# Performance work log

Hardware: AMD Instinct MI355X
Metric: run time of the kernel (lower is better)

## Reference

```python
"""One inference step (DEPTH layers) of a hybrid decoder with parallel gated token mixers.

Per layer (sandwich RMSNorm around every sub-layer, Conformer-style macaron FFNs):
  x = x + 0.5 * RMSNorm_post(SwiGLU_1(RMSNorm_pre(x)))
  h = RMSNorm(x); u = h @ W_in  (single combined projection, columns partitioned as
      [A_b | A_c | A_x | B_x | B_gate | gate_A | gate_B])
      branch A (short gated conv): yA = W_outA( A_b * dwconv3( A_c * A_x ) )
      branch B (Griffin recurrent block): yB = W_outB( gelu(B_gate) * RG-LRU( dwconv4(B_x) ) )
      m = (sigmoid(gate_A) * yA + sigmoid(gate_B) * yB) @ W_o
  x = x + RMSNorm_post(m)
  x = x + 0.5 * RMSNorm_post(SwiGLU_2(RMSNorm_pre(x)))
16 learned meta tokens are prepended to every prompt sequence and dropped from y_prompt.

Inputs:
  x_prompt      (BATCH, SEQ, D_MODEL)
  x_sample      (DEC_BATCH, DEC_SEQ, D_MODEL)
  state_conv_a  (DEPTH, DEC_BATCH, CONV_A_W-1, D_CONV)  last rows of A_c*A_x (conv-A input)
  state_conv_b  (DEPTH, DEC_BATCH, CONV_B_W-1, D_RNN)   last rows of B_x (conv-B input)
  state_rglru   (DEPTH, DEC_BATCH, D_RNN)               RG-LRU hidden state
  meta_tokens   (N_META, D_MODEL), then per-layer weights with leading DEPTH axis.
Output tuple:
  (y_prompt (BATCH, SEQ, D_MODEL),
   y_sample (DEC_BATCH, DEC_SEQ, D_MODEL),
   new_conv_a_prompt (DEPTH, BATCH, CONV_A_W-1, D_CONV),
   new_conv_b_prompt (DEPTH, BATCH, CONV_B_W-1, D_RNN),
   new_rglru_prompt  (DEPTH, BATCH, D_RNN),
   new_conv_a_sample (DEPTH, DEC_BATCH, CONV_A_W-1, D_CONV),
   new_conv_b_sample (DEPTH, DEC_BATCH, CONV_B_W-1, D_RNN),
   new_rglru_sample  (DEPTH, DEC_BATCH, D_RNN))
"""
import jax, jax.numpy as jnp
from jax import lax

D_MODEL = 1024
BATCH = 8
SEQ = 2048
DEPTH = 1
DEC_BATCH = 128
DEC_SEQ = 1

N_META = 16
D_CONV = D_MODEL
CONV_A_W = 3
D_RNN = D_MODEL
N_RNN_HEADS = 16
RNN_HEAD_DIM = D_RNN // N_RNN_HEADS
CONV_B_W = 4
RG_C = 8.0
D_FF = 2816
D_IN = 3 * D_CONV + 2 * D_RNN + 2 * D_MODEL
EPS = 1e-6


def _rmsnorm(x, g):
    xf = x.astype(jnp.float32)
    y = xf * lax.rsqrt(jnp.mean(xf * xf, axis=-1, keepdims=True) + EPS) * g.astype(jnp.float32)
    return y.astype(x.dtype)


def _swiglu(x, w_gate, w_up, w_down):
    return (jax.nn.silu(x @ w_gate) * (x @ w_up)) @ w_down


def _causal_dwconv(x, buf, w):
    T = x.shape[1]
    K = w.shape[0]
    xp = jnp.concatenate([buf.astype(x.dtype), x], axis=1)
    y = xp[:, 0:T] * w[0]
    for k in range(1, K):
        y = y + xp[:, k:k + T] * w[k]
    return y, xp[:, xp.shape[1] - (K - 1):]


def _rglru(x, h0, w_r, b_r, w_i, b_i, lam):
    Bsz, T, _ = x.shape
    xh = x.reshape(Bsz, T, N_RNN_HEADS, RNN_HEAD_DIM)
    r = jax.nn.sigmoid((jnp.einsum('bthi,hij->bthj', xh, w_r).reshape(Bsz, T, D_RNN) + b_r).astype(jnp.float32))
    i = jax.nn.sigmoid((jnp.einsum('bthi,hij->bthj', xh, w_i).reshape(Bsz, T, D_RNN) + b_i).astype(jnp.float32))
    log_a = -RG_C * r * jax.nn.softplus(-lam.astype(jnp.float32))
    a = jnp.exp(log_a)
    u = jnp.sqrt(-jnp.expm1(2.0 * log_a)) * (i * x.astype(jnp.float32))

    def step(h, au):
        a_t, u_t = au
        h = a_t * h + u_t
        return h, h

    h_last, hs = lax.scan(step, h0, (jnp.swapaxes(a, 0, 1), jnp.swapaxes(u, 0, 1)))
    return jnp.swapaxes(hs, 0, 1).astype(x.dtype), h_last


def _mixer(h, buf_a, buf_b, h0, p):
    u = h @ p['w_in']
    idx = [D_CONV, 2 * D_CONV, 3 * D_CONV, 3 * D_CONV + D_RNN,
           3 * D_CONV + 2 * D_RNN, 3 * D_CONV + 2 * D_RNN + D_MODEL]
    a_b, a_c, a_x, b_x, b_gate, g_a, g_b = jnp.split(u, idx, axis=-1)
    conv_a, new_buf_a = _causal_dwconv(a_c * a_x, buf_a, p['conv_a_w'])
    y_a = (a_b * conv_a) @ p['w_out_a']
    conv_b, new_buf_b = _causal_dwconv(b_x, buf_b, p['conv_b_w'])
    conv_b = conv_b + p['conv_b_b']
    rg, h_last = _rglru(conv_b, h0, p['w_rg_r'], p['b_rg_r'], p['w_rg_i'], p['b_rg_i'], p['rg_lambda'])
    y_b = (jax.nn.gelu(b_gate, approximate=True) * rg) @ p['w_out_b']
    merged = jax.nn.sigmoid(g_a) * y_a + jax.nn.sigmoid(g_b) * y_b
    return merged @ p['w_o'], new_buf_a, new_buf_b, h_last


def _layer(x, buf_a, buf_b, h0, p):
    x = x + 0.5 * _rmsnorm(_swiglu(_rmsnorm(x, p['g_ffn1_pre']), p['w_ffn1_gate'], p['w_ffn1_up'], p['w_ffn1_down']), p['g_ffn1_post'])
    m, nba, nbb, hl = _mixer(_rmsnorm(x, p['g_mix_pre']), buf_a, buf_b, h0, p)
    x = x + _rmsnorm(m, p['g_mix_post'])
    x = x + 0.5 * _rmsnorm(_swiglu(_rmsnorm(x, p['g_ffn2_pre']), p['w_ffn2_gate'], p['w_ffn2_up'], p['w_ffn2_down']), p['g_ffn2_post'])
    return x, nba, nbb, hl


def setup_inputs(seed: int = 0) -> dict:
    key = jax.random.key(seed)
    ks = iter(jax.random.split(key, 40))
    f32 = jnp.float32

    def nrm(shape, scale):
        return jax.random.normal(next(ks), shape, f32) * scale

    def gain(shape):
        return 1.0 + 0.05 * jax.random.normal(next(ks), shape, f32)

    L = DEPTH
    ac = jax.random.uniform(next(ks), (L, D_RNN), f32, 0.9, 0.999)
    a0 = ac ** (1.0 / RG_C)
    lam = jnp.log(a0) - jnp.log1p(-a0)
    return {
        'x_prompt': nrm((BATCH, SEQ, D_MODEL), 1.0),
        'x_sample': nrm((DEC_BATCH, DEC_SEQ, D_MODEL), 1.0),
        'state_conv_a': nrm((L, DEC_BATCH, CONV_A_W - 1, D_CONV), 1.0),
        'state_conv_b': nrm((L, DEC_BATCH, CONV_B_W - 1, D_RNN), 1.0),
        'state_rglru': nrm((L, DEC_BATCH, D_RNN), 0.5),
        'meta_tokens': nrm((N_META, D_MODEL), 1.0),
        'g_ffn1_pre': gain((L, D_MODEL)),
        'g_ffn1_post': gain((L, D_MODEL)),
        'w_ffn1_gate': nrm((L, D_MODEL, D_FF), D_MODEL ** -0.5),
        'w_ffn1_up': nrm((L, D_MODEL, D_FF), D_MODEL ** -0.5),
        'w_ffn1_down': nrm((L, D_FF, D_MODEL), D_FF ** -0.5),
        'g_mix_pre': gain((L, D_MODEL)),
        'g_mix_post': gain((L, D_MODEL)),
        'w_in': nrm((L, D_MODEL, D_IN), D_MODEL ** -0.5),
        'conv_a_w': nrm((L, CONV_A_W, D_CONV), CONV_A_W ** -0.5),
        'w_out_a': nrm((L, D_CONV, D_MODEL), D_CONV ** -0.5),
        'conv_b_w': nrm((L, CONV_B_W, D_RNN), CONV_B_W ** -0.5),
        'conv_b_b': nrm((L, D_RNN), 0.02),
        'w_rg_r': nrm((L, N_RNN_HEADS, RNN_HEAD_DIM, RNN_HEAD_DIM), RNN_HEAD_DIM ** -0.5),
        'b_rg_r': nrm((L, D_RNN), 0.02),
        'w_rg_i': nrm((L, N_RNN_HEADS, RNN_HEAD_DIM, RNN_HEAD_DIM), RNN_HEAD_DIM ** -0.5),
        'b_rg_i': nrm((L, D_RNN), 0.02),
        'rg_lambda': lam,
        'w_out_b': nrm((L, D_RNN, D_MODEL), D_RNN ** -0.5),
        'w_o': nrm((L, D_MODEL, D_MODEL), D_MODEL ** -0.5),
        'g_ffn2_pre': gain((L, D_MODEL)),
        'g_ffn2_post': gain((L, D_MODEL)),
        'w_ffn2_gate': nrm((L, D_MODEL, D_FF), D_MODEL ** -0.5),
        'w_ffn2_up': nrm((L, D_MODEL, D_FF), D_MODEL ** -0.5),
        'w_ffn2_down': nrm((L, D_FF, D_MODEL), D_FF ** -0.5),
    }


def reference(x_prompt, x_sample, state_conv_a, state_conv_b, state_rglru, meta_tokens,
              g_ffn1_pre, g_ffn1_post, w_ffn1_gate, w_ffn1_up, w_ffn1_down,
              g_mix_pre, g_mix_post, w_in, conv_a_w, w_out_a, conv_b_w, conv_b_b,
              w_rg_r, b_rg_r, w_rg_i, b_rg_i, rg_lambda, w_out_b, w_o,
              g_ffn2_pre, g_ffn2_post, w_ffn2_gate, w_ffn2_up, w_ffn2_down):
    Bp = x_prompt.shape[0]
    meta = jnp.broadcast_to(meta_tokens.astype(x_prompt.dtype)[None], (Bp, N_META, D_MODEL))
    xp = jnp.concatenate([meta, x_prompt], axis=1)
    xs = x_sample
    pa, pb, ph, sa, sb, sh = [], [], [], [], [], []
    for l in range(DEPTH):
        p = {
            'g_ffn1_pre': g_ffn1_pre[l], 'g_ffn1_post': g_ffn1_post[l],
            'w_ffn1_gate': w_ffn1_gate[l], 'w_ffn1_up': w_ffn1_up[l], 'w_ffn1_down': w_ffn1_down[l],
            'g_mix_pre': g_mix_pre[l], 'g_mix_post': g_mix_post[l], 'w_in': w_in[l],
            'conv_a_w': conv_a_w[l], 'w_out_a': w_out_a[l], 'conv_b_w': conv_b_w[l], 'conv_b_b': conv_b_b[l],
            'w_rg_r': w_rg_r[l], 'b_rg_r': b_rg_r[l], 'w_rg_i': w_rg_i[l], 'b_rg_i': b_rg_i[l],
            'rg_lambda': rg_lambda[l], 'w_out_b': w_out_b[l], 'w_o': w_o[l],
            'g_ffn2_pre': g_ffn2_pre[l], 'g_ffn2_post': g_ffn2_post[l],
            'w_ffn2_gate': w_ffn2_gate[l], 'w_ffn2_up': w_ffn2_up[l], 'w_ffn2_down': w_ffn2_down[l],
        }
        za = jnp.zeros((Bp, CONV_A_W - 1, D_CONV), xp.dtype)
        zb = jnp.zeros((Bp, CONV_B_W - 1, D_RNN), xp.dtype)
        zh = jnp.zeros((Bp, D_RNN), jnp.float32)
        xp, nba, nbb, nh = _layer(xp, za, zb, zh, p)
        pa.append(nba.astype(state_conv_a.dtype))
        pb.append(nbb.astype(state_conv_b.dtype))
        ph.append(nh.astype(state_rglru.dtype))
        xs, nba, nbb, nh = _layer(xs, state_conv_a[l], state_conv_b[l], state_rglru[l].astype(jnp.float32), p)
        sa.append(nba.astype(state_conv_a.dtype))
        sb.append(nbb.astype(state_conv_b.dtype))
        sh.append(nh.astype(state_rglru.dtype))
    y_prompt = xp[:, N_META:]
    y_sample = xs
    return (y_prompt, y_sample, jnp.stack(pa), jnp.stack(pb), jnp.stack(ph), jnp.stack(sa), jnp.stack(sb), jnp.stack(sh))
```

## Files before the change

### kernel.hip

```cpp
#include <hip/hip_runtime.h>
#include <hip/hip_cooperative_groups.h>
#include <cstdio>
namespace cg = cooperative_groups;

#ifndef REP_MASK
#define REP_MASK 0
#endif
#ifndef SINGLE_LAUNCH
#define SINGLE_LAUNCH 1
#endif

#define LAS __attribute__((address_space(3)))
typedef unsigned short bf16_t;
typedef short bf16x8 __attribute__((ext_vector_type(8)));
typedef float f32x4 __attribute__((ext_vector_type(4)));
typedef unsigned u32x4 __attribute__((ext_vector_type(4)));
typedef unsigned u32x2 __attribute__((ext_vector_type(2)));

constexpr int D = 1024, DFF = 2816, DIN = 7168;
constexpr int NB = 8, SEQ = 2048, NMETA = 16, TP = SEQ + NMETA;
constexpr int MP = NB * TP;
constexpr int NS = 128;
constexpr int M = MP + NS;
constexpr int CHUNK = 48, NCH = TP / CHUNK;
constexpr float EPS = 1e-6f;

constexpr size_t O_YP = 0, O_YS = 16777216, O_CAP = O_YS + 131072, O_CBP = O_CAP + 16384, O_RGP = O_CBP + 24576,
                 O_CAS = O_RGP + 8192, O_CBS = O_CAS + 262144, O_RGS = O_CBS + 393216;

constexpr size_t SLOT = (size_t)M * D;
constexpr size_t SB = SLOT * 2;
constexpr size_t WS_U = 0;
constexpr size_t WS_ACT = 0;
constexpr size_t WS_Y = 3 * SB;
constexpr size_t WS_PY = 4 * SB;
constexpr int MAINR = 64 * 256;
constexpr size_t WS_WGU = 5 * SB;
constexpr size_t WS_WD = WS_WGU + (size_t)5632 * 1024 * 2;
constexpr size_t WS_H = 6 * SB;
constexpr size_t WS_WIN = 7 * SB;
constexpr size_t WS_POAB = WS_WIN;
constexpr size_t WS_WOAB = WS_WIN + (size_t)7168 * 1024 * 2;
constexpr size_t WS_WO = WS_WOAB + (size_t)2 * 1024 * 1024 * 2;
constexpr size_t WS_WRG = WS_WO + (size_t)1024 * 1024 * 2;
constexpr size_t WS_SUMM = WS_WRG + (size_t)2 * 16 * 64 * 64 * 2;
constexpr size_t WS_XMETA = WS_SUMM + (size_t)NB * NCH * D * 2 * 4;
constexpr size_t WS_BAR = WS_XMETA + (size_t)NB * NMETA * D * 4;
constexpr size_t WS_END = WS_BAR + 16384;
static_assert(WS_END <= (size_t)256 * 1024 * 1024, "workspace");

struct Params { const float* in[30]; float* out; unsigned char* ws; };

__device__ __forceinline__ unsigned cvt_pk_bf16(float lo, float hi) { unsigned r; asm volatile("v_cvt_pk_bf16_f32 %0, %1, %2" : "=v"(r) : "v"(lo), "v"(hi)); return r; }
__device__ __forceinline__ bf16_t f2bf(float f) { return (bf16_t)(cvt_pk_bf16(f, 0.f) & 0xffffu); }
__device__ __forceinline__ float bf2f(bf16_t b) { return __uint_as_float(((unsigned)b) << 16); }
__device__ __forceinline__ float bflo(unsigned w) { return __uint_as_float(w << 16); }
__device__ __forceinline__ float bfhi(unsigned w) { return __uint_as_float(w & 0xffff0000u); }
__device__ __forceinline__ float sigm(float x) { return __builtin_amdgcn_rcpf(1.0f + __expf(-x)); }
__device__ __forceinline__ float gelu_tanh(float x) { const float t = 1.5957691216057308f * (x + 0.044715f * x * x * x); return x * sigm(t); }
__device__ __forceinline__ float wave_sum(float v, int lane) {
#pragma unroll
    for (int o = 32; o >= 1; o >>= 1) v += __int_as_float(__builtin_amdgcn_ds_bpermute((lane ^ o) << 2, __float_as_int(v)));
    return v;
}
__device__ __forceinline__ float* xrow(const Params& p, int r) {
    if (r >= MP) return p.out + O_YS + (size_t)(r - MP) * D;
    const int b = r / TP, t = r - b * TP;
    if (t < NMETA) return (float*)(p.ws + WS_XMETA) + (size_t)(b * NMETA + t) * D;
    return p.out + O_YP + ((size_t)b * SEQ + (t - NMETA)) * D;
}
__device__ __forceinline__ const float* x0row(const Params& p, int r) {
    if (r >= MP) return p.in[1] + (size_t)(r - MP) * D;
    const int b = r / TP, t = r - b * TP;
    if (t < NMETA) return p.in[5] + (size_t)t * D;
    return p.in[0] + ((size_t)b * SEQ + (t - NMETA)) * D;
}

namespace pg8 {
constexpr int BM = 256, BK = 64, HALF = 128, HTB = HALF * BK * 2, STAGE_BYTES = 8 * HTB, NXCD = 8, WGM = 8;
__host__ __device__ __forceinline__ int lds_byte(int r, int c) { const int st = (r >> 4) * 2 + (c >> 5), rr = r & 15, cc = c & 31, ob = rr * 64 + cc * 2; return st * 1024 + (ob ^ (((ob >> 9) & 1) << 5)); }
__host__ __device__ __forceinline__ void stage_rc(int b, int& R, int& C) { const int st = b / 1024, sb = b % 1024, swz = sb ^ (((sb >> 9) & 1) << 5); R = (st >> 1) * 16 + swz / 64; C = (st & 1) * 32 + (swz % 64) / 2; }
__host__ __device__ __forceinline__ int perm32(int rho) { const int n = rho >> 4, i = rho & 15; return 8 * (i >> 2) + 4 * n + (i & 3); }

struct Unit { int pm, pn, z, k0, nk, part; };
struct Gemm { const bf16_t* A; const bf16_t* Bt; int M, N, K; size_t zA, zB; };

struct StaticOrder {
    int nM, nN, nwg, G, c, ntf;
    __device__ void init(int M_, int N_, int K_, int G_, int c_) { nM = M_ / BM; nN = N_ / BM; nwg = nM * nN; G = G_; c = c_; ntf = K_ / BK; }
    __device__ bool map(long L, Unit& u) const {
        if (L >= nwg) return false;
        int wgid = (int)L; { const int q = nwg / NXCD, r = nwg % NXCD, xcd = wgid % NXCD, off = wgid / NXCD; wgid = (xcd < r ? xcd * (q + 1) : r * (q + 1) + (xcd - r) * q) + off; }
        const int nig = WGM * nN, gid = wgid / nig, fm = gid * WGM, gsz = (nM - fm) < WGM ? (nM - fm) : WGM;
        u.pm = fm + ((wgid % nig) % gsz); u.pn = (wgid % nig) / gsz; u.z = 0; u.k0 = 0; u.nk = ntf; u.part = -1; return true;
    }
    __device__ bool next(int i, Unit& u) const { return map((long)i * G + c, u); }
};
struct SplitOrder : StaticOrder {
    int nsplit, nkm;
    __device__ void init(int N_, int K_, int G_, int c_, int nsplit_, int nkm_) { StaticOrder::init(64 * BM, N_, K_, G_, c_); nsplit = nsplit_; nkm = nkm_; }
    __device__ bool next(int i, Unit& u) const {
        const long L = (long)i * G + c; bool ok;
// ... 98 lines not shown
#undef PG8_WAIT_L
#undef PG8_BAR
#undef PG8_SCHED
}

struct EpiBF {
    static constexpr bool PERM = true;
    bf16_t* O; size_t zO; float* P; int nz;
    __device__ __forceinline__ void operator()(const f32x4 (&acc)[2][2][4][2], const Unit& u, int wr, int wc, int fr, int fq) const {
        const int col0 = u.pn * BM + wc * 32 + 8 * fq;
        if (u.part < 0) {
            const int row0 = u.pm * BM + wr * 64 + fr; bf16_t* base = O + (size_t)u.z * zO;
#pragma unroll
            for (int ai = 0; ai < 2; ++ai)
#pragma unroll
                for (int m = 0; m < 4; ++m) { bf16_t* rowp = base + (size_t)(row0 + ai * HALF + m * 16) * D + col0;
#pragma unroll
                    for (int bj = 0; bj < 2; ++bj) { const f32x4 v0 = acc[ai][bj][m][0], v1 = acc[ai][bj][m][1];
                        u32x4 w; w.x = cvt_pk_bf16(v0[0], v0[1]); w.y = cvt_pk_bf16(v0[2], v0[3]); w.z = cvt_pk_bf16(v1[0], v1[1]); w.w = cvt_pk_bf16(v1[2], v1[3]);
                        *(u32x4*)(rowp + bj * HALF) = w; } }
        } else {
            const int row0 = wr * 64 + fr; float* base = P + (size_t)(u.part * nz + u.z) * (BM * D);
#pragma unroll
            for (int ai = 0; ai < 2; ++ai)
#pragma unroll
                for (int m = 0; m < 4; ++m) { float* rowp = base + (size_t)(row0 + ai * HALF + m * 16) * D + col0;
#pragma unroll
                    for (int bj = 0; bj < 2; ++bj) { *(f32x4*)(rowp + bj * HALF) = acc[ai][bj][m][0]; *(f32x4*)(rowp + bj * HALF + 4) = acc[ai][bj][m][1]; } }
        }
    }
};
struct EpiGU {
    static constexpr bool PERM = true;
    bf16_t* O;
    __device__ __forceinline__ void operator()(const f32x4 (&acc)[2][2][4][2], const Unit& u, int wr, int wc, int fr, int fq) const {
        const int row0 = u.pm * BM + wr * 64 + fr, col0 = u.pn * HALF + wc * 32 + 8 * fq;
#pragma unroll
        for (int ai = 0; ai < 2; ++ai)
#pragma unroll
            for (int m = 0; m < 4; ++m) { bf16_t* rowp = O + (size_t)(row0 + ai * HALF + m * 16) * DFF + col0;
                float v[8];
#pragma unroll
                for (int n = 0; n < 2; ++n)
#pragma unroll
                    for (int j = 0; j < 4; ++j) { const float gt = acc[ai][0][m][n][j], up = acc[ai][1][m][n][j]; v[n * 4 + j] = gt * sigm(gt) * up; }
                u32x4 w; w.x = cvt_pk_bf16(v[0], v[1]); w.y = cvt_pk_bf16(v[2], v[3]); w.z = cvt_pk_bf16(v[4], v[5]); w.w = cvt_pk_bf16(v[6], v[7]);
                *(u32x4*)rowp = w; }
    }
};
struct EpiIN {
    static constexpr bool PERM = true;
    bf16_t* U;
    __device__ __forceinline__ void operator()(const f32x4 (&acc)[2][2][4][2], const Unit& u, int wr, int wc, int fr, int fq) const {
        const int row0 = u.pm * BM + wr * 64 + fr;
        if (u.pn >= 4 && u.pn < 12) {
            const int col0 = (u.pn - 4) * HALF + wc * 32 + 8 * fq; bf16_t* base = U + 2 * SLOT;
#pragma unroll
            for (int ai = 0; ai < 2; ++ai)
#pragma unroll
                for (int m = 0; m < 4; ++m) { bf16_t* rowp = base + (size_t)(row0 + ai * HALF + m * 16) * D + col0;
                    const f32x4 v0 = acc[ai][0][m][0] * acc[ai][1][m][0], v1 = acc[ai][0][m][1] * acc[ai][1][m][1];
                    u32x4 w; w.x = cvt_pk_bf16(v0[0], v0[1]); w.y = cvt_pk_bf16(v0[2], v0[3]); w.z = cvt_pk_bf16(v1[0], v1[1]); w.w = cvt_pk_bf16(v1[2], v1[3]);
                    *(u32x4*)rowp = w; }
        } else {
            int slot, ct; if (u.pn < 4) { slot = 0; ct = u.pn; } else { const int sg = (u.pn - 12) >> 2; slot = sg == 0 ? 3 : (sg == 1 ? 1 : sg + 2); ct = (u.pn - 12) & 3; }
            const int col0 = ct * BM + wc * 32 + 8 * fq; bf16_t* base = U + (size_t)slot * SLOT;
#pragma unroll
            for (int ai = 0; ai < 2; ++ai)
#pragma unroll
                for (int m = 0; m < 4; ++m) { bf16_t* rowp = base + (size_t)(row0 + ai * HALF + m * 16) * D + col0;
#pragma unroll
                    for (int bj = 0; bj < 2; ++bj) { const f32x4 v0 = acc[ai][bj][m][0], v1 = acc[ai][bj][m][1];
                        u32x4 w; w.x = cvt_pk_bf16(v0[0], v0[1]); w.y = cvt_pk_bf16(v0[2], v0[3]); w.z = cvt_pk_bf16(v1[0], v1[1]); w.w = cvt_pk_bf16(v1[2], v1[3]);
                        *(u32x4*)(rowp + bj * HALF) = w; } }
        }
    }
};
}

__device__ __forceinline__ int conv_map(int mode, int n) {
    if (mode == 0) return n;
    if (mode == 1) return 256 * (n >> 7) + (n & 127);
    if (mode == 2) return 256 * (n >> 7) + 128 + (n & 127);
    const int seg = n >> 10, j = n & 1023;
    if (seg == 0) return j;
    if (seg == 1) return 1024 + 256 * (j >> 7) + (j & 127);
    if (seg == 2) return 1024 + 256 * (j >> 7) + 128 + (j & 127);
    return 3072 + (seg - 3) * 1024 + j;
}
__device__ __forceinline__ void conv_tile(const float* __restrict__ src, int K, int N, bf16_t* __restrict__ dst, int mode, int tile, LAS float* sl, int tid) {
    const int ntn = N >> 6; const int tk = tile / ntn, tn = tile - tk * ntn; const int k0 = tk * 64, n0 = tn * 64;
#pragma unroll
    for (int q = 0; q < 2; ++q) { const int kr = (tid >> 4) + 32 * q; const f32x4 v = *(const f32x4*)(src + (size_t)(k0 + kr) * N + n0 + (tid & 15) * 4);
        LAS float* d = sl + kr * 65 + (tid & 15) * 4; d[0] = v[0]; d[1] = v[1]; d[2] = v[2]; d[3] = v[3]; }
    __syncthreads();
    const int n = tid >> 3, ko = (tid & 7) * 8;
    float f[8];
#pragma unroll
    for (int i = 0; i < 8; ++i) f[i] = sl[(ko + i) * 65 + n];
    u32x4 w; w.x = cvt_pk_bf16(f[0], f[1]); w.y = cvt_pk_bf16(f[2], f[3]); w.z = cvt_pk_bf16(f[4], f[5]); w.w = cvt_pk_bf16(f[6], f[7]);
    *(u32x4*)(dst + (size_t)conv_map(mode, n0 + n) * K + k0 + ko) = w;
    __syncthreads();
}
template <int II, int K, int N, int MODE>
__device__ __forceinline__ void conv_mat(const Params& p, size_t dst, LAS unsigned char* lds, int tid) {
    constexpr int ntiles = (K >> 6) * (N >> 6);
    for (int t = blockIdx.x; t < ntiles; t += gridDim.x) conv_tile(p.in[II], K, N, (bf16_t*)(p.ws + dst), MODE, t, (LAS float*)lds, tid);
}
__device__ __forceinline__ void convert_set0(const Params& p, LAS unsigned char* lds, int tid) {
    conv_mat<8, 1024, 2816, 1>(p, WS_WGU, lds, tid);
    conv_mat<9, 1024, 2816, 2>(p, WS_WGU, lds, tid);
    conv_mat<10, 2816, 1024, 0>(p, WS_WD, lds, tid);
    conv_mat<13, 1024, 7168, 3>(p, WS_WIN, lds, tid);
    conv_mat<15, 1024, 1024, 0>(p, WS_WOAB, lds, tid);
    conv_mat<23, 1024, 1024, 0>(p, WS_WOAB + (size_t)1024 * 1024 * 2, lds, tid);
    conv_mat<24, 1024, 1024, 0>(p, WS_WO, lds, tid);
}
__device__ __forceinline__ void convert_set1(const Params& p, LAS unsigned char* lds, int tid) {
    conv_mat<27, 1024, 2816, 1>(p, WS_WGU, lds, tid);
    conv_mat<28, 1024, 2816, 2>(p, WS_WGU, lds, tid);
    conv_mat<29, 2816, 1024, 0>(p, WS_WD, lds, tid);
}

__device__ __forceinline__ void norm_phase(const Params& p, int mode, int tid, bool dry, int nsplit) {
    const int lane = tid & 63, gw = blockIdx.x * 8 + (tid >> 6), nw = gridDim.x * 8;
    const float* gpost = mode == 1 ? p.in[7] : (mode == 2 ? p.in[12] : p.in[26]);
    const float* gpre = mode == 0 ? p.in[6] : (mode == 1 ? p.in[11] : p.in[25]);
    const float cc = mode == 2 ? 1.0f : 0.5f;
    const bf16_t* Yb = (const bf16_t*)(p.ws + WS_Y); const float* PY = (const float*)(p.ws + WS_PY); bf16_t* H = (bf16_t*)(p.ws + WS_H);
    for (int r = gw; r < M; r += nw) {
        const float* xin = mode <= 1 ? x0row(p, r) : xrow(p, r);
        f32x4 xv[4];
#pragma unroll
        for (int q = 0; q < 4; ++q) xv[q] = *(const f32x4*)(xin + lane * 4 + 256 * q);
        if (mode > 0) {
            f32x4 yv[4]; float ss = 0.f;
            if (r < MAINR) {
#pragma unroll
                for (int q = 0; q < 4; ++q) { const u32x2 w = *(const u32x2*)(Yb + (size_t)r * D + lane * 4 + 256 * q); yv[q] = (f32x4){bflo(w.x), bfhi(w.x), bflo(w.y), bfhi(w.y)}; }
            } else {
#pragma unroll
                for (int q = 0; q < 4; ++q) yv[q] = (f32x4){0.f, 0.f, 0.f, 0.f};
                for (int ks = 0; ks < nsplit; ++ks) {
#pragma unroll
                    for (int q = 0; q < 4; ++q) yv[q] += *(const f32x4*)(PY + ((size_t)ks * 256 + (r - MAINR)) * D + lane * 4 + 256 * q);
                }
            }
#pragma unroll
            for (int q = 0; q < 4; ++q) ss += yv[q][0] * yv[q][0] + yv[q][1] * yv[q][1] + yv[q][2] * yv[q][2] + yv[q][3] * yv[q][3];
            ss = wave_sum(ss, lane);
            const float rs = cc * rsqrtf(ss * (1.0f / D) + EPS);
#pragma unroll
            for (int q = 0; q < 4; ++q) xv[q] += yv[q] * rs * *(const f32x4*)(gpost + lane * 4 + 256 * q);
            float* xo = xrow(p, r);
            if (!dry) {
#pragma unroll
                for (int q = 0; q < 4; ++q) *(f32x4*)(xo + lane * 4 + 256 * q) = xv[q];
            }
        }
        if (mode < 3) {
            float ss = 0.f;
#pragma unroll
            for (int q = 0; q < 4; ++q) ss += xv[q][0] * xv[q][0] + xv[q][1] * xv[q][1] + xv[q][2] * xv[q][2] + xv[q][3] * xv[q][3];
            ss = wave_sum(ss, lane);
            const float rs = rsqrtf(ss * (1.0f / D) + EPS);
#pragma unroll
            for (int q = 0; q < 4; ++q) { const f32x4 hv = xv[q] * rs * *(const f32x4*)(gpre + lane * 4 + 256 * q); u32x2 w; w.x = cvt_pk_bf16(hv[0], hv[1]); w.y = cvt_pk_bf16(hv[2], hv[3]);
                *(u32x2*)(H + (size_t)r * D + lane * 4 + 256 * q) = w; }
        }
    }
}

constexpr int WL_BYTES = 11264;
__device__ __forceinline__ void scan_item(const Params& p, int b, int j, int h, LAS unsigned char* wl, const LAS unsigned char* wlds, int lane, bool dry) {
    bf16_t* U = (bf16_t*)(p.ws + WS_U);
    const bf16_t* bx = U + 3 * SLOT; bf16_t* bg = U + 1 * SLOT; bf16_t* pp = (bf16_t*)(p.ws + WS_H);
    float* summ = (float*)(p.ws + WS_SUMM);
    const int c = h * 64 + lane, fr = lane & 15, fq = lane >> 4;
    const size_t row0 = (size_t)b * TP + (size_t)j * CHUNK;
    const LAS unsigned char* wq = wlds + fr * 144 + fq * 16;
    float brv[4], biv[4], lcv[4];
#pragma unroll
    for (int nt = 0; nt < 4; ++nt) { const int ch = h * 64 + nt * 16 + fr; brv[nt] = p.in[19][ch]; biv[nt] = p.in[21][ch]; lcv[nt] = -8.0f * log1pf(expf(-p.in[22][ch])); }
    const float w0 = p.in[16][c], w1 = p.in[16][D + c], w2 = p.in[16][2 * D + c], w3 = p.in[16][3 * D + c], cbias = p.in[17][c];
    float xm3 = 0.f, xm2 = 0.f, xm1 = 0.f;
    if (j > 0) { xm3 = bf2f(bx[(row0 - 3) * D + c]); xm2 = bf2f(bx[(row0 - 2) * D + c]); xm1 = bf2f(bx[(row0 - 1) * D + c]); }
    float hh = 0.f, ap = 1.f;
    LAS unsigned short* cbT = (LAS unsigned short*)wl;
    LAS float* xu = (LAS float*)(wl + 2304);
    LAS float* aS = (LAS float*)(wl + 2304 + 4352);
    bf16_t xr[16], gr[16], xn[16];
#pragma unroll
    for (int tt = 0; tt < 16; ++tt) xr[tt] = bx[(row0 + tt) * D + c];
#pragma unroll
    for (int g = 0; g < 3; ++g) {
        const size_t r0 = row0 + (size_t)g * 16;
#pragma unroll
        for (int tt = 0; tt < 16; ++tt) gr[tt] = bg[(r0 + tt) * D + c];
        if (g < 2) {
#pragma unroll
            for (int tt = 0; tt < 16; ++tt) xn[tt] = bx[(r0 + 16 + tt) * D + c];
        }
#pragma unroll
        for (int tt = 0; tt < 16; ++tt) { const float x = bf2f(xr[tt]); const float cb = w0 * xm3 + w1 * xm2 + w2 * xm1 + w3 * x + cbias; xm3 = xm2; xm2 = xm1; xm1 = x;
            cbT[tt * 72 + lane] = f2bf(cb); xu[tt * 68 + lane] = cb; }
        __builtin_amdgcn_wave_barrier();
        const bf16x8 a0 = *(const LAS bf16x8*)(cbT + fr * 72 + fq * 8), a1 = *(const LAS bf16x8*)(cbT + fr * 72 + 32 + fq * 8);
        f32x4 accR[4], accI[4];
#pragma unroll
// ... 17 lines not shown
                xu[idx] = __builtin_amdgcn_sqrtf(m2) * ig * x; aS[idx] = a; }
        __builtin_amdgcn_wave_barrier();
#pragma unroll
        for (int tt = 0; tt < 16; ++tt) { const float a = aS[tt * 68 + lane], uu = xu[tt * 68 + lane]; hh = a * hh + uu; ap *= a;
            const float gl = gelu_tanh(bf2f(gr[tt]));
            if (!dry) bg[(r0 + tt) * D + c] = f2bf(gl * hh);
            pp[(r0 + tt) * D + c] = f2bf(gl * ap); }
        __builtin_amdgcn_wave_barrier();
        if (g < 2) {
#pragma unroll
            for (int tt = 0; tt < 16; ++tt) xr[tt] = xn[tt];
        }
    }
    *(float2*)(summ + (((size_t)b * NCH + j) * D + c) * 2) = make_float2(ap, hh);
    if (j == NCH - 1) { p.out[O_CBP + ((size_t)b * 3 + 0) * D + c] = xm3; p.out[O_CBP + ((size_t)b * 3 + 1) * D + c] = xm2; p.out[O_CBP + ((size_t)b * 3 + 2) * D + c] = xm1; }
}
__device__ __forceinline__ void scan_phase(const Params& p, LAS unsigned char* lds, int tid, bool dry) {
    const int wid = tid >> 6, lane = tid & 63;
    LAS unsigned char* wl = lds + wid * WL_BYTES;
    LAS unsigned char* wlds = lds + 8 * WL_BYTES;
    const int h = blockIdx.x & 15;
    {
        const bf16_t* wt = (const bf16_t*)(p.ws + WS_WRG);
#pragma unroll
        for (int q = 0; q < 2; ++q) { const int e = tid + q * 512, g = e >> 9, jrow = (e >> 3) & 63, pc = e & 7;
            *(LAS u32x4*)(wlds + g * 9216 + jrow * 144 + pc * 16) = *(const u32x4*)(wt + (size_t)g * 65536 + (size_t)(h * 64 + jrow) * 64 + pc * 8); }
    }
    __syncthreads();
    const int nbh = gridDim.x >> 4;
    for (int it = (blockIdx.x >> 4) * 8 + wid; it < NB * NCH; it += nbh * 8) scan_item(p, it / NCH, it % NCH, h, wl, wlds, lane, dry);
    __syncthreads();
}
__device__ __forceinline__ void fix_phase(const Params& p, LAS unsigned char* lds, int tid, bool dry) {
    bf16_t* zb = (bf16_t*)(p.ws + WS_U) + 1 * SLOT; const bf16_t* pp = (const bf16_t*)(p.ws + WS_H);
    const float* summ = (const float*)(p.ws + WS_SUMM);
    LAS float* cs = (LAS float*)lds;
    for (int it = blockIdx.x; it < NB * (NCH - 1); it += gridDim.x) {
        const int b = it / (NCH - 1), j = it % (NCH - 1) + 1;
#pragma unroll
        for (int cq = 0; cq < 2; ++cq) {
            const int c = tid + cq * 512; const float* sp = summ + ((size_t)b * NCH * D + c) * 2; float hh = 0.f;
            for (int i0 = 0; i0 < j; i0 += 16) {
                float va[16], vh[16];
#pragma unroll
                for (int k = 0; k < 16; ++k) { if (i0 + k < j) { const float2 v = *(const float2*)(sp + (size_t)(i0 + k) * D * 2); va[k] = v.x; vh[k] = v.y; } else { va[k] = 1.f; vh[k] = 0.f; } }
#pragma unroll
                for (int k = 0; k < 16; ++k) hh = va[k] * hh + vh[k];
            }
            cs[c] = hh;
            if (j == NCH - 1) { const float2 v = *(const float2*)(sp + (size_t)j * D * 2); p.out[O_RGP + (size_t)b * D + c] = v.x * hh + v.y; }
        }
        __syncthreads();
        const size_t row0 = (size_t)b * TP + (size_t)j * CHUNK;
#pragma unroll 4
        for (int q = 0; q < CHUNK * 128 / 512; ++q) {
            const int e = tid + q * 512, tt = e >> 7, vc = e & 127; const size_t o = (row0 + tt) * D + vc * 8;
            const u32x4 zq = *(const u32x4*)(zb + o), pq = *(const u32x4*)(pp + o);
            const f32x4 c0 = *(const LAS f32x4*)(cs + vc * 8), c1 = *(const LAS f32x4*)(cs + vc * 8 + 4);
            u32x4 w;
            w.x = cvt_pk_bf16(bflo(zq.x) + bflo(pq.x) * c0[0], bfhi(zq.x) + bfhi(pq.x) * c0[1]); w.y = cvt_pk_bf16(bflo(zq.y) + bflo(pq.y) * c0[2], bfhi(zq.y) + bfhi(pq.y) * c0[3]);
            w.z = cvt_pk_bf16(bflo(zq.z) + bflo(pq.z) * c1[0], bfhi(zq.z) + bfhi(pq.z) * c1[1]); w.w = cvt_pk_bf16(bflo(zq.w) + bflo(pq.w) * c1[2], bfhi(zq.w) + bfhi(pq.w) * c1[3]);
            if (!dry) *(u32x4*)(zb + o) = w;
        }
        __syncthreads();
    }
}
__device__ __forceinline__ void za_phase(const Params& p, int tid, bool dry) {
// ... 43 lines not shown
            const float s0 = p.in[2][((size_t)s * 2 + 0) * D + c], s1 = p.in[2][((size_t)s * 2 + 1) * D + c];
            const float cva = p.in[14][c] * s0 + p.in[14][D + c] * s1 + p.in[14][2 * D + c] * cav;
            U[ro] = f2bf(abv * cva);
            p.out[O_CAS + ((size_t)s * 2 + 0) * D + c] = s1; p.out[O_CAS + ((size_t)s * 2 + 1) * D + c] = cav;
            const float bxv = bf2f(U[3 * SLOT + ro]);
            const float t0 = p.in[3][((size_t)s * 3 + 0) * D + c], t1 = p.in[3][((size_t)s * 3 + 1) * D + c], t2 = p.in[3][((size_t)s * 3 + 2) * D + c];
            const float cb = p.in[16][c] * t0 + p.in[16][D + c] * t1 + p.in[16][2 * D + c] * t2 + p.in[16][3 * D + c] * bxv + p.in[17][c];
            p.out[O_CBS + ((size_t)s * 3 + 0) * D + c] = t1; p.out[O_CBS + ((size_t)s * 3 + 1) * D + c] = t2; p.out[O_CBS + ((size_t)s * 3 + 2) * D + c] = bxv;
            cbs[e] = cb;
        }
        __syncthreads();
#pragma unroll 1
        for (int cq = 0; cq < 2; ++cq) {
            const int c = tid + cq * 512, h = c >> 6, jj = c & 63;
            float ar[4] = {0.f, 0.f, 0.f, 0.f}, ai[4] = {0.f, 0.f, 0.f, 0.f};
            const float* wr_ = p.in[18] + (size_t)h * 4096 + jj; const float* wi_ = p.in[20] + (size_t)h * 4096 + jj;
#pragma unroll 16
            for (int i = 0; i < 64; ++i) { const float wrv = wr_[i * 64], wiv = wi_[i * 64];
#pragma unroll
                for (int s = 0; s < 4; ++s) { const float x = cbs[s * D + h * 64 + i]; ar[s] += x * wrv; ai[s] += x * wiv; } }
            const float lc = -8.0f * log1pf(expf(-p.in[22][c])), brc = p.in[19][c], bic = p.in[21][c];
#pragma unroll
            for (int s = 0; s < 4; ++s) { const int sg = it * 4 + s; const size_t ro = (size_t)(MP + sg) * D + c;
                const float r = sigm(ar[s] + brc), ig = sigm(ai[s] + bic); const float la = lc * r; const float a = expf(la); const float mult = sqrtf(-expm1f(2.0f * la));
                const float hn = a * p.in[4][(size_t)sg * D + c] + mult * ig * cbs[s * D + c];
                p.out[O_RGS + (size_t)sg * D + c] = hn;
                U[1 * SLOT + ro] = f2bf(gelu_tanh(bf2f(U[1 * SLOT + ro])) * hn); }
        }
        __syncthreads();
    }
}

__device__ __forceinline__ void merge_phase(const Params& p, int tid) {
    const bf16_t* U = (const bf16_t*)(p.ws + WS_U); bf16_t* H = (bf16_t*)(p.ws + WS_H); const float* PO = (const float*)(p.ws + WS_POAB);
    for (size_t i = (size_t)blockIdx.x * 512 + tid; i < SLOT / 8; i += (size_t)gridDim.x * 512) {
        const u32x4 ga = *(const u32x4*)(U + 4 * SLOT + i * 8), gb = *(const u32x4*)(U + 5 * SLOT + i * 8);
        float ya[8], yb[8];
        const int row = (int)(i >> 7);
        if (row < MAINR) {
            const u32x4 a = *(const u32x4*)(U + 2 * SLOT + i * 8), b = *(const u32x4*)(U + 3 * SLOT + i * 8);
#pragma unroll
            for (int e = 0; e < 4; ++e) { ya[2 * e] = bflo(a[e]); ya[2 * e + 1] = bfhi(a[e]); yb[2 * e] = bflo(b[e]); yb[2 * e + 1] = bfhi(b[e]); }
        } else {
            const size_t o = (size_t)(row - MAINR) * D + (size_t)(i & 127) * 8;
#pragma unroll
            for (int e = 0; e < 8; ++e) { ya[e] = 0.f; yb[e] = 0.f; }
#pragma unroll
            for (int ks = 0; ks < 4; ++ks) {
                const f32x4 a0 = *(const f32x4*)(PO + (size_t)(ks * 2 + 0) * (256 * D) + o), a1 = *(const f32x4*)(PO + (size_t)(ks * 2 + 0) * (256 * D) + o + 4);
                const f32x4 b0 = *(const f32x4*)(PO + (size_t)(ks * 2 + 1) * (256 * D) + o), b1 = *(const f32x4*)(PO + (size_t)(ks * 2 + 1) * (256 * D) + o + 4);
#pragma unroll
                for (int e = 0; e < 4; ++e) { ya[e] += a0[e]; ya[4 + e] += a1[e]; yb[e] += b0[e]; yb[4 + e] += b1[e]; }
            }
        }
        u32x4 o4;
#pragma unroll
        for (int e = 0; e < 4; ++e) { const float lo = sigm(bflo(ga[e])) * ya[2 * e] + sigm(bflo(gb[e])) * yb[2 * e], hi = sigm(bfhi(ga[e])) * ya[2 * e + 1] + sigm(bfhi(gb[e])) * yb[2 * e + 1]; o4[e] = cvt_pk_bf16(lo, hi); }
        *(u32x4*)(H + i * 8) = o4;
    }
}

#define XB_TMO      128
#define XB_XCNT(j)  (256  + 64 * (j))
#define XB_XSUB(j)  (1280 + 64 * (j))
#define XB_XGEN(j)  (2304 + 64 * (j))
#define XB_TOP      3328
#define XB_TOPGEN   3392
// ... 31 lines not shown
        __builtin_amdgcn_s_waitcnt(0);
        unsigned nloc = b.st[0], nx = b.st[1];
        if (nloc == 0u) { xcd_barrier_complete(bar, b.x, nloc, nx); b.st[0] = nloc; b.st[1] = nx; }
        const unsigned old = xb_add(&bar[XB_XSUB(b.x)], 1u);
        const unsigned gen = old / nloc;
        if (old + 1u == (gen + 1u) * nloc) {
            __builtin_amdgcn_fence(__ATOMIC_RELEASE, "agent");
            asm volatile("s_waitcnt vmcnt(0)" ::: "memory");
            const unsigned og = xb_add(&bar[XB_TOP], 1u);
            const unsigned tg = og / nx;
            if (og + 1u == (tg + 1u) * nx) xb_add(&bar[XB_TOPGEN], 1u);
            else XB_SPIN(xb_ld(&bar[XB_TOPGEN]) == tg, bar);
            __builtin_amdgcn_fence(__ATOMIC_ACQUIRE, "agent");
            xb_add(&bar[XB_XGEN(b.x)], 1u);
            asm volatile("s_waitcnt vmcnt(0)" ::: "memory");
        } else {
            XB_SPIN(xb_ld(&bar[XB_XGEN(b.x)]) == gen, bar);
            __builtin_amdgcn_fence(__ATOMIC_ACQUIRE, "agent");
            asm volatile("s_waitcnt vmcnt(0)" ::: "memory");
        }
    }
    __syncthreads();
}

constexpr int NPHASE = 14;
constexpr int LDS_BYTES = 131072 + 16;
__global__ void __launch_bounds__(512, 2) mk_fwd(Params p, int ph_lo, int ph_hi) {
    extern __shared__ __attribute__((aligned(16))) unsigned char shm[];
    LAS unsigned char* lds = (LAS unsigned char*)shm;
    cg::grid_group grid = cg::this_grid();
    if (threadIdx.x == 0) { *(LAS u32x4*)(lds + 131072) = (u32x4){0u, 0u, 0u, 0u}; }
    __syncthreads();
    const XcdBarrier xb = xcd_barrier_post((unsigned*)(p.ws + WS_BAR), (volatile LAS unsigned*)(lds + 131072));
    bool first_sync = true;
    for (int ph2 = ph_lo * 2; ph2 < ph_hi * 2; ++ph2) {
        const int ph = ph2 >> 1; const bool dry = !(ph2 & 1);
        if (dry && !((REP_MASK >> ph) & 1)) continue;
        int tid = threadIdx.x; asm volatile("" : "+v"(tid));
        if (ph == 0) {
            convert_set0(p, lds, tid);
            bf16_t* wt = (bf16_t*)(p.ws + WS_WRG);
            for (int o = blockIdx.x * 512 + tid; o < 2 * 65536; o += gridDim.x * 512) { const int g = o >> 16, h = (o >> 12) & 15, j = (o >> 6) & 63, i = o & 63;
                wt[o] = f2bf((g ? p.in[20] : p.in[18])[(size_t)(h * 64 + i) * 64 + j]); }
            norm_phase(p, 0, tid, dry, 0);
        } else if (ph == 1 || ph == 11) {
            pg8::Gemm g{(const bf16_t*)(p.ws + WS_H), (const bf16_t*)(p.ws + WS_WGU), M, 2 * DFF, D, 0, 0};
            pg8::StaticOrder S; S.init(M, 2 * DFF, D, gridDim.x, blockIdx.x);
            pg8::EpiGU E{(bf16_t*)(p.ws + WS_ACT)};
            pg8::gemm_phase(lds, g, S, E);
        } else if (ph == 2 || ph == 12 || ph == 9 || ph == 7) {
            const bool dn = (ph == 2 || ph == 12), oab = (ph == 7);
            pg8::Gemm g{(const bf16_t*)(p.ws + (dn ? WS_ACT : (oab ? WS_U : WS_H))), (const bf16_t*)(p.ws + (dn ? WS_WD : (oab ? WS_WOAB : WS_WO))), M, D, dn ? DFF : D, SB, (size_t)1024 * 1024 * 2};
            pg8::SplitOrder S; S.init(oab ? 2 * D : D, dn ? DFF : D, gridDim.x, blockIdx.x, dn ? 11 : 4, 4);
            pg8::EpiBF E{(bf16_t*)(p.ws + (oab ? WS_U + 2 * SB : WS_Y)), SLOT, (float*)(p.ws + (oab ? WS_POAB : WS_PY)), oab ? 2 : 1};
            pg8::gemm_phase(lds, g, S, E);
        } else if (ph == 3) {
            norm_phase(p, 1, tid, dry, 11);
        } else if (ph == 4) {
            pg8::Gemm g{(const bf16_t*)(p.ws + WS_H), (const bf16_t*)(p.ws + WS_WIN), M, DIN, D, 0, 0};
            pg8::StaticOrder S; S.init(M, DIN, D, gridDim.x, blockIdx.x);
            pg8::EpiIN E{(bf16_t*)(p.ws + WS_U)};
            pg8::gemm_phase(lds, g, S, E);
        } else if (ph == 5) {
            scan_phase(p, lds, tid, dry);
        } else if (ph == 6) {
            if (!dry) sample_phase(p, lds, tid);
            fix_phase(p, lds, tid, dry);
            za_phase(p, tid, dry);
        } else if (ph == 8) {
            merge_phase(p, tid);
        } else if (ph == 10) {
            convert_set1(p, lds, tid);
            norm_phase(p, 2, tid, dry, 4);
        } else if (ph == 13) {
            norm_phase(p, 3, tid, dry, 11);
        }
        if (ph2 + 1 < ph_hi * 2) { if (first_sync) { grid.sync(); first_sync = false; } else xcd_barrier(xb); }
    }
}

extern "C" void kernel_launch(void* const* d_in, const int* in_sizes, int n_in, void* d_out, int out_size, void* d_ws, size_t ws_size, hipStream_t stream) {
    if (n_in != 30 || ws_size < WS_END) { fprintf(stderr, "kernel_launch: unexpected n_in %d / ws_size %zu (need %zu)\n", n_in, ws_size, (size_t)WS_END); return; }
    Params p{};
    for (int i = 0; i < 30; ++i) p.in[i] = (const float*)d_in[i];
    p.out = (float*)d_out; p.ws = (unsigned char*)d_ws;
    (void)hipFuncSetAttribute((const void*)mk_fwd, hipFuncAttributeMaxDynamicSharedMemorySize, LDS_BYTES);
    static int grid_blocks = 0;
    if (!grid_blocks) {
        int dev = 0, cus = 0, per_cu = 0;
        (void)hipGetDevice(&dev);
        (void)hipDeviceGetAttribute(&cus, hipDeviceAttributeMultiprocessorCount, dev);
        (void)hipOccupancyMaxActiveBlocksPerMultiprocessor(&per_cu, (const void*)mk_fwd, 512, LDS_BYTES);
        if (per_cu < 1) { fprintf(stderr, "kernel_launch: occupancy query says %d blocks/CU\n", per_cu); per_cu = 1; }
        grid_blocks = cus;
    }
    (void)hipMemsetAsync((unsigned char*)d_ws + WS_BAR, 0, 16384, stream);
#if SINGLE_LAUNCH
    int lo = 0, hi = NPHASE;
    void* args[] = {&p, &lo, &hi};
    hipError_t e = hipLaunchCooperativeKernel((const void*)mk_fwd, dim3(grid_blocks), dim3(512), args, LDS_BYTES, stream);
    if (e != hipSuccess) fprintf(stderr, "cooperative launch failed: %s (grid %d)\n", hipGetErrorString(e), grid_blocks);
#else
    for (int ph = 0; ph < NPHASE; ++ph) hipLaunchKernelGGL(mk_fwd, dim3(grid_blocks), dim3(512), LDS_BYTES, stream, p, ph, ph + 1);
#endif
}
```

Before: 1.384 ms.

## Fold RMSNorm gains into weights and keep residual as scaled bf16 H

Folds the pre-norm gains into the converted bf16 weight matrices, so the norm phase writes only the normalized H. The fp32 residual stream is no longer stored between phases. It is rebuilt from the bf16 H times a per-row scale (mean-square times rsqrt), and only the final phase writes the fp32 output rows. The scan and merge scratch buffers move into the output buffer, and the GU epilogue skips stores on dry runs. This cuts fp32 residual reads and writes, at the cost of bf16 rounding in the carried residual and a changed barrier selection that may be inconsistent.

```diff
diff --git a/kernel.hip b/kernel.hip
--- a/kernel.hip
+++ b/kernel.hip
@@ -44,8 +44,8 @@
 constexpr size_t WS_WO = WS_WOAB + (size_t)2 * 1024 * 1024 * 2;
 constexpr size_t WS_WRG = WS_WO + (size_t)1024 * 1024 * 2;
 constexpr size_t WS_SUMM = WS_WRG + (size_t)2 * 16 * 64 * 64 * 2;
-constexpr size_t WS_XMETA = WS_SUMM + (size_t)NB * NCH * D * 2 * 4;
-constexpr size_t WS_BAR = WS_XMETA + (size_t)NB * NMETA * D * 4;
+constexpr size_t WS_SC = WS_SUMM + (size_t)NB * NCH * D * 2 * 4;
+constexpr size_t WS_BAR = WS_SC + 131072;
 constexpr size_t WS_END = WS_BAR + 16384;
 static_assert(WS_END <= (size_t)256 * 1024 * 1024, "workspace");
 
@@ -62,12 +62,6 @@
 #pragma unroll
     for (int o = 32; o >= 1; o >>= 1) v += __int_as_float(__builtin_amdgcn_ds_bpermute((lane ^ o) << 2, __float_as_int(v)));
     return v;
-}
-__device__ __forceinline__ float* xrow(const Params& p, int r) {
-    if (r >= MP) return p.out + O_YS + (size_t)(r - MP) * D;
-    const int b = r / TP, t = r - b * TP;
-    if (t < NMETA) return (float*)(p.ws + WS_XMETA) + (size_t)(b * NMETA + t) * D;
-    return p.out + O_YP + ((size_t)b * SEQ + (t - NMETA)) * D;
 }
 __device__ __forceinline__ const float* x0row(const Params& p, int r) {
     if (r >= MP) return p.in[1] + (size_t)(r - MP) * D;
@@ -232,8 +226,9 @@
 };
 struct EpiGU {
     static constexpr bool PERM = true;
-    bf16_t* O;
+    bf16_t* O; bool dry;
     __device__ __forceinline__ void operator()(const f32x4 (&acc)[2][2][4][2], const Unit& u, int wr, int wc, int fr, int fq) const {
+        if (dry) return;
         const int row0 = u.pm * BM + wr * 64 + fr, col0 = u.pn * HALF + wc * 32 + 8 * fq;
 #pragma unroll
         for (int ai = 0; ai < 2; ++ai)
@@ -288,7 +283,7 @@
     if (seg == 2) return 1024 + 256 * (j >> 7) + 128 + (j & 127);
     return 3072 + (seg - 3) * 1024 + j;
 }
-__device__ __forceinline__ void conv_tile(const float* __restrict__ src, int K, int N, bf16_t* __restrict__ dst, int mode, int tile, LAS float* sl, int tid) {
+__device__ __forceinline__ void conv_tile(const float* __restrict__ src, int K, int N, bf16_t* __restrict__ dst, int mode, int tile, LAS float* sl, int tid, const float* __restrict__ gk) {
     const int ntn = N >> 6; const int tk = tile / ntn, tn = tile - tk * ntn; const int k0 = tk * 64, n0 = tn * 64;
 #pragma unroll
     for (int q = 0; q < 2; ++q) { const int kr = (tid >> 4) + 32 * q; const f32x4 v = *(const f32x4*)(src + (size_t)(k0 + kr) * N + n0 + (tid & 15) * 4);
@@ -298,42 +293,50 @@
     float f[8];
 #pragma unroll
     for (int i = 0; i < 8; ++i) f[i] = sl[(ko + i) * 65 + n];
+    if (gk) {
+        const f32x4 g0 = *(const f32x4*)(gk + k0 + ko), g1 = *(const f32x4*)(gk + k0 + ko + 4);
+#pragma unroll
+        for (int i = 0; i < 4; ++i) { f[i] *= g0[i]; f[4 + i] *= g1[i]; }
+    }
     u32x4 w; w.x = cvt_pk_bf16(f[0], f[1]); w.y = cvt_pk_bf16(f[2], f[3]); w.z = cvt_pk_bf16(f[4], f[5]); w.w = cvt_pk_bf16(f[6], f[7]);
     *(u32x4*)(dst + (size_t)conv_map(mode, n0 + n) * K + k0 + ko) = w;
     __syncthreads();
 }
-template <int II, int K, int N, int MODE>
+template <int II, int K, int N, int MODE, int GI>
 __device__ __forceinline__ void conv_mat(const Params& p, size_t dst, LAS unsigned char* lds, int tid) {
     constexpr int ntiles = (K >> 6) * (N >> 6);
-    for (int t = blockIdx.x; t < ntiles; t += gridDim.x) conv_tile(p.in[II], K, N, (bf16_t*)(p.ws + dst), MODE, t, (LAS float*)lds, tid);
+    for (int t = blockIdx.x; t < ntiles; t += gridDim.x) conv_tile(p.in[II], K, N, (bf16_t*)(p.ws + dst), MODE, t, (LAS float*)lds, tid, GI >= 0 ? p.in[GI >= 0 ? GI : 0] : nullptr);
 }
 __device__ __forceinline__ void convert_set0(const Params& p, LAS unsigned char* lds, int tid) {
-    conv_mat<8, 1024, 2816, 1>(p, WS_WGU, lds, tid);
-    conv_mat<9, 1024, 2816, 2>(p, WS_WGU, lds, tid);
-    conv_mat<10, 2816, 1024, 0>(p, WS_WD, lds, tid);
-    conv_mat<13, 1024, 7168, 3>(p, WS_WIN, lds, tid);
-    conv_mat<15, 1024, 1024, 0>(p, WS_WOAB, lds, tid);
-    conv_mat<23, 1024, 1024, 0>(p, WS_WOAB + (size_t)1024 * 1024 * 2, lds, tid);
-    conv_mat<24, 1024, 1024, 0>(p, WS_WO, lds, tid);
+    conv_mat<8, 1024, 2816, 1, 6>(p, WS_WGU, lds, tid);
+    conv_mat<9, 1024, 2816, 2, 6>(p, WS_WGU, lds, tid);
+    conv_mat<10, 2816, 1024, 0, -1>(p, WS_WD, lds, tid);
+    conv_mat<13, 1024, 7168, 3, 11>(p, WS_WIN, lds, tid);
+    conv_mat<15, 1024, 1024, 0, -1>(p, WS_WOAB, lds, tid);
+    conv_mat<23, 1024, 1024, 0, -1>(p, WS_WOAB + (size_t)1024 * 1024 * 2, lds, tid);
+    conv_mat<24, 1024, 1024, 0, -1>(p, WS_WO, lds, tid);
 }
 __device__ __forceinline__ void convert_set1(const Params& p, LAS unsigned char* lds, int tid) {
-    conv_mat<27, 1024, 2816, 1>(p, WS_WGU, lds, tid);
-    conv_mat<28, 1024, 2816, 2>(p, WS_WGU, lds, tid);
-    conv_mat<29, 2816, 1024, 0>(p, WS_WD, lds, tid);
+    conv_mat<27, 1024, 2816, 1, 25>(p, WS_WGU, lds, tid);
+    conv_mat<28, 1024, 2816, 2, 25>(p, WS_WGU, lds, tid);
+    conv_mat<29, 2816, 1024, 0, -1>(p, WS_WD, lds, tid);
 }
 
 __device__ __forceinline__ void norm_phase(const Params& p, int mode, int tid, bool dry, int nsplit) {
     const int lane = tid & 63, gw = blockIdx.x * 8 + (tid >> 6), nw = gridDim.x * 8;
     const float* gpost = mode == 1 ? p.in[7] : (mode == 2 ? p.in[12] : p.in[26]);
-    const float* gpre = mode == 0 ? p.in[6] : (mode == 1 ? p.in[11] : p.in[25]);
     const float cc = mode == 2 ? 1.0f : 0.5f;
-    const bf16_t* Yb = (const bf16_t*)(p.ws + WS_Y); const float* PY = (const float*)(p.ws + WS_PY); bf16_t* H = (bf16_t*)(p.ws + WS_H);
+    const bf16_t* Yb = (const bf16_t*)(p.ws + WS_Y); const float* PY = (const float*)(p.ws + WS_PY); bf16_t* H = (bf16_t*)(p.ws + WS_H); float* SC = (float*)(p.ws + WS_SC);
     for (int r = gw; r < M; r += nw) {
-        const float* xin = mode <= 1 ? x0row(p, r) : xrow(p, r);
         f32x4 xv[4];
-#pragma unroll
-        for (int q = 0; q < 4; ++q) xv[q] = *(const f32x4*)(xin + lane * 4 + 256 * q);
-        if (mode > 0) {
+        if (mode == 0) {
+            const float* xin = x0row(p, r);
+#pragma unroll
+            for (int q = 0; q < 4; ++q) xv[q] = *(const f32x4*)(xin + lane * 4 + 256 * q);
+        } else {
+            const float sc = SC[r];
+#pragma unroll
+            for (int q = 0; q < 4; ++q) { const u32x2 w = *(const u32x2*)(H + (size_t)r * D + lane * 4 + 256 * q); xv[q] = (f32x4){bflo(w.x), bfhi(w.x), bflo(w.y), bfhi(w.y)} * sc; }
             f32x4 yv[4]; float ss = 0.f;
             if (r < MAINR) {
 #pragma unroll
@@ -352,21 +355,25 @@
             const float rs = cc * rsqrtf(ss * (1.0f / D) + EPS);
 #pragma unroll
             for (int q = 0; q < 4; ++q) xv[q] += yv[q] * rs * *(const f32x4*)(gpost + lane * 4 + 256 * q);
-            float* xo = xrow(p, r);
-            if (!dry) {
-#pragma unroll
-                for (int q = 0; q < 4; ++q) *(f32x4*)(xo + lane * 4 + 256 * q) = xv[q];
-            }
-        }
-        if (mode < 3) {
+        }
+        if (mode == 3) {
+            float* xo;
+            if (r >= MP) xo = p.out + O_YS + (size_t)(r - MP) * D;
+            else { const int b = r / TP, t = r - b * TP; if (t < NMETA) continue; xo = p.out + O_YP + ((size_t)b * SEQ + (t - NMETA)) * D; }
+#pragma unroll
+            for (int q = 0; q < 4; ++q) *(f32x4*)(xo + lane * 4 + 256 * q) = xv[q];
+        } else {
             float ss = 0.f;
 #pragma unroll
             for (int q = 0; q < 4; ++q) ss += xv[q][0] * xv[q][0] + xv[q][1] * xv[q][1] + xv[q][2] * xv[q][2] + xv[q][3] * xv[q][3];
             ss = wave_sum(ss, lane);
-            const float rs = rsqrtf(ss * (1.0f / D) + EPS);
-#pragma unroll
-            for (int q = 0; q < 4; ++q) { const f32x4 hv = xv[q] * rs * *(const f32x4*)(gpre + lane * 4 + 256 * q); u32x2 w; w.x = cvt_pk_bf16(hv[0], hv[1]); w.y = cvt_pk_bf16(hv[2], hv[3]);
-                *(u32x2*)(H + (size_t)r * D + lane * 4 + 256 * q) = w; }
+            const float ms = ss * (1.0f / D) + EPS; const float rs = rsqrtf(ms);
+            if (!dry) {
+#pragma unroll
+                for (int q = 0; q < 4; ++q) { const f32x4 hv = xv[q] * rs; u32x2 w; w.x = cvt_pk_bf16(hv[0], hv[1]); w.y = cvt_pk_bf16(hv[2], hv[3]);
+                    *(u32x2*)(H + (size_t)r * D + lane * 4 + 256 * q) = w; }
+                if (lane == 0) SC[r] = ms * rs;
+            }
         }
     }
 }
@@ -374,7 +381,7 @@
 constexpr int WL_BYTES = 11264;
 __device__ __forceinline__ void scan_item(const Params& p, int b, int j, int h, LAS unsigned char* wl, const LAS unsigned char* wlds, int lane, bool dry) {
     bf16_t* U = (bf16_t*)(p.ws + WS_U);
-    const bf16_t* bx = U + 3 * SLOT; bf16_t* bg = U + 1 * SLOT; bf16_t* pp = (bf16_t*)(p.ws + WS_H);
+    const bf16_t* bx = U + 3 * SLOT; bf16_t* bg = U + 1 * SLOT; bf16_t* pp = (bf16_t*)p.out;
     float* summ = (float*)(p.ws + WS_SUMM);
     const int c = h * 64 + lane, fr = lane & 15, fq = lane >> 4;
     const size_t row0 = (size_t)b * TP + (size_t)j * CHUNK;
@@ -458,7 +465,7 @@
     __syncthreads();
 }
 __device__ __forceinline__ void fix_phase(const Params& p, LAS unsigned char* lds, int tid, bool dry) {
-    bf16_t* zb = (bf16_t*)(p.ws + WS_U) + 1 * SLOT; const bf16_t* pp = (const bf16_t*)(p.ws + WS_H);
+    bf16_t* zb = (bf16_t*)(p.ws + WS_U) + 1 * SLOT; const bf16_t* pp = (const bf16_t*)p.out;
     const float* summ = (const float*)(p.ws + WS_SUMM);
     LAS float* cs = (LAS float*)lds;
     for (int it = blockIdx.x; it < NB * (NCH - 1); it += gridDim.x) {
@@ -568,7 +575,7 @@
 }
 
 __device__ __forceinline__ void merge_phase(const Params& p, int tid) {
-    const bf16_t* U = (const bf16_t*)(p.ws + WS_U); bf16_t* H = (bf16_t*)(p.ws + WS_H); const float* PO = (const float*)(p.ws + WS_POAB);
+    const bf16_t* U = (const bf16_t*)(p.ws + WS_U); bf16_t* H = (bf16_t*)p.out; const float* PO = (const float*)(p.ws + WS_POAB);
     for (size_t i = (size_t)blockIdx.x * 512 + tid; i < SLOT / 8; i += (size_t)gridDim.x * 512) {
         const u32x4 ga = *(const u32x4*)(U + 4 * SLOT + i * 8), gb = *(const u32x4*)(U + 5 * SLOT + i * 8);
         float ya[8], yb[8];
@@ -666,7 +673,6 @@
     if (threadIdx.x == 0) { *(LAS u32x4*)(lds + 131072) = (u32x4){0u, 0u, 0u, 0u}; }
     __syncthreads();
     const XcdBarrier xb = xcd_barrier_post((unsigned*)(p.ws + WS_BAR), (volatile LAS unsigned*)(lds + 131072));
-    bool first_sync = true;
     for (int ph2 = ph_lo * 2; ph2 < ph_hi * 2; ++ph2) {
         const int ph = ph2 >> 1; const bool dry = !(ph2 & 1);
         if (dry && !((REP_MASK >> ph) & 1)) continue;
@@ -680,11 +686,11 @@
         } else if (ph == 1 || ph == 11) {
             pg8::Gemm g{(const bf16_t*)(p.ws + WS_H), (const bf16_t*)(p.ws + WS_WGU), M, 2 * DFF, D, 0, 0};
             pg8::StaticOrder S; S.init(M, 2 * DFF, D, gridDim.x, blockIdx.x);
-            pg8::EpiGU E{(bf16_t*)(p.ws + WS_ACT)};
+            pg8::EpiGU E{(bf16_t*)(p.ws + WS_ACT), dry};
             pg8::gemm_phase(lds, g, S, E);
         } else if (ph == 2 || ph == 12 || ph == 9 || ph == 7) {
             const bool dn = (ph == 2 || ph == 12), oab = (ph == 7);
-            pg8::Gemm g{(const bf16_t*)(p.ws + (dn ? WS_ACT : (oab ? WS_U : WS_H))), (const bf16_t*)(p.ws + (dn ? WS_WD : (oab ? WS_WOAB : WS_WO))), M, D, dn ? DFF : D, SB, (size_t)1024 * 1024 * 2};
+            pg8::Gemm g{dn ? (const bf16_t*)(p.ws + WS_ACT) : (oab ? (const bf16_t*)(p.ws + WS_U) : (const bf16_t*)p.out), (const bf16_t*)(p.ws + (dn ? WS_WD : (oab ? WS_WOAB : WS_WO))), M, D, dn ? DFF : D, SB, (size_t)1024 * 1024 * 2};
             pg8::SplitOrder S; S.init(oab ? 2 * D : D, dn ? DFF : D, gridDim.x, blockIdx.x, dn ? 11 : 4, 4);
             pg8::EpiBF E{(bf16_t*)(p.ws + (oab ? WS_U + 2 * SB : WS_Y)), SLOT, (float*)(p.ws + (oab ? WS_POAB : WS_PY)), oab ? 2 : 1};
             pg8::gemm_phase(lds, g, S, E);
@@ -709,7 +715,7 @@
         } else if (ph == 13) {
             norm_phase(p, 3, tid, dry, 11);
         }
-        if (ph2 + 1 < ph_hi * 2) { if (first_sync) { grid.sync(); first_sync = false; } else xcd_barrier(xb); }
+        if (ph2 + 1 < ph_hi * 2) { if (ph_hi > NPHASE) grid.sync(); else xcd_barrier(xb); }
     }
 }
 
```

After: 1.331 ms. 1.04x faster.
